# Optimization experiments

Hardware: AMD Instinct MI355X
Metric: run time of the kernel (lower is better)

Reference implementation:

```python
"""Four-layer conditioned hybrid decoder trunk.

Even layers: one combined input projection whose columns are split between a
Griffin recurrent block (width-4 causal depthwise conv + RG-LRU, GeLU gate
branch) and an xLSTM mLSTM matrix-memory block (chunkwise-parallel,
exponential input gate, sigmoid forget gate, running-max stabiliser). The two
head-group outputs are concatenated and mapped back by one output projection.
Odd layers: stick-breaking attention (no softmax, no positional encoding,
strictly causal), swept in 128-query blocks over the causal key prefix.
Every token mixer is followed by a SwiGLU FFN. Every sub-layer is pre-RMSNorm
with adaLN shift/scale/gate from the per-sequence conditioning vector c.

Inputs:  x (BATCH, SEQ, D_MODEL) float32, c (BATCH, D_MODEL) float32, weights.
Output:  (BATCH, SEQ, D_MODEL).
"""
import jax, jax.numpy as jnp
from jax import lax
import numpy as np

D_MODEL = 2048
BATCH = 2
SEQ = 4096
DEPTH = 4

MIX_WIDTH = D_MODEL
EPS = 1e-6
LRU_WIDTH = MIX_WIDTH // 2
LRU_BLOCKS = 8
LRU_BLOCK_W = LRU_WIDTH // LRU_BLOCKS
CONV_W = 4
LRU_C = 8.0
MLSTM_WIDTH = MIX_WIDTH // 2
MLSTM_HEADS = 4
MLSTM_DV = MLSTM_WIDTH // MLSTM_HEADS
MLSTM_DK = MLSTM_DV // 2
MLSTM_QK = MLSTM_HEADS * MLSTM_DK
MLSTM_CHUNK = 128
AB_IN = 2 * LRU_WIDTH + 2 * MLSTM_QK + 2 * MLSTM_WIDTH + 2 * MLSTM_HEADS
SB_HEADS = 16
SB_HEAD_DIM = MIX_WIDTH // SB_HEADS
SB_BLOCK = 128
FFN_HIDDEN = ((8 * D_MODEL // 3 + 255) // 256) * 256


def rmsnorm(x, g):
    xf = x.astype(jnp.float32)
    y = xf * lax.rsqrt(jnp.mean(xf * xf, axis=-1, keepdims=True) + EPS)
    return (y * g.astype(jnp.float32)).astype(x.dtype)


def causal_depthwise_conv(x, w, b):
    C = x.shape[-1]
    y = lax.conv_general_dilated(x, w[:, None, :], window_strides=(1,), padding=[(CONV_W - 1, 0)],
                                 dimension_numbers=("NWC", "WIO", "NWC"), feature_group_count=C)
    return y + b


def _linear_recurrence_combine(e1, e2):
    a1, b1 = e1
    a2, b2 = e2
    return a1 * a2, a2 * b1 + b2


def rglru(x, gate_w, gate_b, lam):
    B, S, _ = x.shape
    xb = x.reshape(B, S, LRU_BLOCKS, LRU_BLOCK_W)
    g = jnp.einsum("bsnd,gnde->gbsne", xb, gate_w).reshape(2, B, S, LRU_WIDTH) + gate_b[:, None, None, :]
    r = jax.nn.sigmoid(g[0])
    i = jax.nn.sigmoid(g[1])
    log_a = LRU_C * r * jax.nn.log_sigmoid(lam)
    a = jnp.exp(log_a)
    u = jnp.sqrt(-jnp.expm1(2.0 * log_a)) * (i * x)
    _, h = lax.associative_scan(_linear_recurrence_combine, (a, u), axis=1)
    return h


def mlstm_chunkwise(q, k, v, ig, fg):
    B, S, H, _ = q.shape
    L = MLSTM_CHUNK
    NC = S // L

    def chunks(t):
        t = t.reshape((B, NC, L, H) + t.shape[3:])
        return jnp.moveaxis(jnp.moveaxis(t, 1, 0), 3, 2)

    qc = chunks(q)
    kc = chunks(k * (MLSTM_DK ** -0.5))
    vc = chunks(v)
    lic = chunks(ig)
    lfc = chunks(jax.nn.log_sigmoid(fg))
    causal = jnp.tril(jnp.ones((L, L), dtype=bool))

    def step(carry, xs):
        C, n, m = carry
        qb, kb, vb, li, lf = xs
        bcum = jnp.cumsum(lf, axis=-1)
        Dm = jnp.where(causal, bcum[..., :, None] - bcum[..., None, :] + li[..., None, :], -jnp.inf)
        m_inter = bcum + m[..., None]
        m_t = jnp.maximum(m_inter, jnp.max(Dm, axis=-1))
        w_intra = jnp.exp(Dm - m_t[..., None])
        w_inter = jnp.exp(m_inter - m_t)
        s = jnp.einsum("bhtd,bhsd->bhts", qb, kb) * w_intra
        num = jnp.einsum("bhts,bhsv->bhtv", s, vb) + w_inter[..., None] * jnp.einsum("bhvd,bhtd->bhtv", C, qb)
        den = jnp.sum(s, axis=-1) + w_inter * jnp.einsum("bhd,bhtd->bht", n, qb)
        h = num / jnp.maximum(jnp.abs(den), jnp.exp(-m_t))[..., None]
        b_last = bcum[..., -1]
        gk = b_last[..., None] - bcum + li
        m_new = jnp.maximum(b_last + m, jnp.max(gk, axis=-1))
        decay = jnp.exp(b_last + m - m_new)
        wk = jnp.exp(gk - m_new[..., None])
        C_new = decay[..., None, None] * C + jnp.einsum("bhs,bhsv,bhsd->bhvd", wk, vb, kb)
        n_new = decay[..., None] * n + jnp.einsum("bhs,bhsd->bhd", wk, kb)
        return (C_new, n_new, m_new), h

    init = (jnp.zeros((B, H, MLSTM_DV, MLSTM_DK), jnp.float32),
            jnp.zeros((B, H, MLSTM_DK), jnp.float32),
            jnp.zeros((B, H), jnp.float32))
    _, hs = lax.scan(step, init, (qc, kc, vc, lic, lfc))
    return jnp.transpose(hs, (1, 0, 3, 2, 4)).reshape(B, S, H, MLSTM_DV)


def rglru_mlstm_mixer(h, w_in, w_out, conv_w, conv_b, gate_w, gate_b, lam, m_gate_b, m_norm_g):
    B, S, _ = h.shape
    f32 = jnp.float32
    proj = (h @ w_in).astype(f32)
    cuts = np.cumsum([LRU_WIDTH, LRU_WIDTH, MLSTM_QK, MLSTM_QK, MLSTM_WIDTH, MLSTM_WIDTH, MLSTM_HEADS])
    xa, ya, q, k, v, o, ig, fg = jnp.split(proj, cuts, axis=-1)
    xa = causal_depthwise_conv(xa, conv_w.astype(f32), conv_b.astype(f32))
    out_a = rglru(xa, gate_w.astype(f32), gate_b.astype(f32), lam.astype(f32)) * jax.nn.gelu(ya)
    mgb = m_gate_b.astype(f32)
    hb = mlstm_chunkwise(q.reshape(B, S, MLSTM_HEADS, MLSTM_DK), k.reshape(B, S, MLSTM_HEADS, MLSTM_DK),
                         v.reshape(B, S, MLSTM_HEADS, MLSTM_DV), ig + mgb[0], fg + mgb[1])
    hb = hb * lax.rsqrt(jnp.mean(hb * hb, axis=-1, keepdims=True) + EPS)
    hb = hb * m_norm_g.astype(f32).reshape(MLSTM_HEADS, MLSTM_DV)
    out_b = hb.reshape(B, S, MLSTM_WIDTH) * jax.nn.sigmoid(o)
    mix = jnp.concatenate([out_a, out_b], axis=-1).astype(h.dtype)
    return mix @ w_out


def _stick_breaking_block(qb, kp, vp, start):
    z = jnp.einsum("bhtd,bhsd->bhts", qb, kp) * (SB_HEAD_DIM ** -0.5)
    t_idx = start + jnp.arange(qb.shape[2])
    s_idx = jnp.arange(kp.shape[2])
    mask = s_idx[None, :] < t_idx[:, None]
    log_omb = jnp.where(mask, -jax.nn.softplus(z), 0.0)
    rev = lax.cumsum(log_omb, axis=3, reverse=True)
    log_A = jax.nn.log_sigmoid(z) + (rev - log_omb)
    A = jnp.where(mask, jnp.exp(log_A), 0.0)
    return jnp.einsum("bhts,bhsd->bhtd", A, vp)


def stick_breaking_mixer(h, w_qkv, w_out):
    B, S, _ = h.shape
    qkv = (h @ w_qkv).astype(jnp.float32).reshape(B, S, 3, SB_HEADS, SB_HEAD_DIM)
    qkv = jnp.transpose(qkv, (2, 0, 3, 1, 4))
    q, k, v = qkv[0], qkv[1], qkv[2]
    outs = []
    for start in range(0, S, SB_BLOCK):
        end = start + SB_BLOCK
        outs.append(_stick_breaking_block(q[:, :, start:end], k[:, :, :end], v[:, :, :end], start))
    o = jnp.concatenate(outs, axis=2)
    o = jnp.transpose(o, (0, 2, 1, 3)).reshape(B, S, SB_HEADS * SB_HEAD_DIM).astype(h.dtype)
    return o @ w_out


def swiglu(h, w1, w3, w2):
    return (jax.nn.silu(h @ w1) * (h @ w3)) @ w2


def setup_inputs(seed: int = 0) -> dict:
    key = jax.random.key(seed)
    ks = jax.random.split(key, 24)
    f32 = jnp.float32
    ne, no = (DEPTH + 1) // 2, DEPTH // 2

    def nrm(k, shape, scale):
        return jax.random.normal(k, shape, f32) * scale

    u = jax.random.uniform(ks[13], (ne, LRU_WIDTH), f32, 0.9, 0.999)
    mlstm_gate_b = jnp.stack([nrm(ks[14], (ne, MLSTM_HEADS), 0.1),
                              jax.random.uniform(ks[15], (ne, MLSTM_HEADS), f32, 3.0, 6.0)], axis=1)
    return {
        "x": nrm(ks[0], (BATCH, SEQ, D_MODEL), 1.0),
        "c": nrm(ks[1], (BATCH, D_MODEL), 1.0),
        "ada_w": nrm(ks[2], (DEPTH, 2, D_MODEL, 3 * D_MODEL), 0.5 * D_MODEL ** -0.5),
        "ada_b": nrm(ks[3], (DEPTH, 2, 3 * D_MODEL), 0.02),
        "norm_g": 1.0 + nrm(ks[4], (DEPTH, 2, D_MODEL), 0.02),
        "final_g": 1.0 + nrm(ks[5], (D_MODEL,), 0.02),
        "ffn_w1": nrm(ks[6], (DEPTH, D_MODEL, FFN_HIDDEN), D_MODEL ** -0.5),
        "ffn_w3": nrm(ks[7], (DEPTH, D_MODEL, FFN_HIDDEN), D_MODEL ** -0.5),
        "ffn_w2": nrm(ks[8], (DEPTH, FFN_HIDDEN, D_MODEL), FFN_HIDDEN ** -0.5),
        "ab_w_in": nrm(ks[9], (ne, D_MODEL, AB_IN), D_MODEL ** -0.5),
        "ab_w_out": nrm(ks[10], (ne, MIX_WIDTH, D_MODEL), MIX_WIDTH ** -0.5),
        "lru_conv_w": nrm(ks[11], (ne, CONV_W, LRU_WIDTH), CONV_W ** -0.5),
        "lru_conv_b": nrm(ks[12], (ne, LRU_WIDTH), 0.02),
        "lru_gate_w": nrm(ks[16], (ne, 2, LRU_BLOCKS, LRU_BLOCK_W, LRU_BLOCK_W), LRU_BLOCK_W ** -0.5),
        "lru_gate_b": nrm(ks[17], (ne, 2, LRU_WIDTH), 0.02),
        "lru_lambda": jnp.log(u) - jnp.log1p(-u),
        "mlstm_gate_b": mlstm_gate_b,
        "mlstm_norm_g": 1.0 + nrm(ks[18], (ne, MLSTM_WIDTH), 0.02),
        "sb_w_qkv": nrm(ks[19], (no, D_MODEL, 3 * SB_HEADS * SB_HEAD_DIM), D_MODEL ** -0.5),
        "sb_w_out": nrm(ks[20], (no, SB_HEADS * SB_HEAD_DIM, D_MODEL), (SB_HEADS * SB_HEAD_DIM) ** -0.5),
    }


def reference(x, c, ada_w, ada_b, norm_g, final_g, ffn_w1, ffn_w3, ffn_w2,
              ab_w_in, ab_w_out, lru_conv_w, lru_conv_b, lru_gate_w, lru_gate_b, lru_lambda,
              mlstm_gate_b, mlstm_norm_g, sb_w_qkv, sb_w_out):
    c_act = jax.nn.silu(c)
    for layer in range(DEPTH):
        j = layer // 2
        shift, scale, gate = jnp.split(c_act @ ada_w[layer, 0] + ada_b[layer, 0], 3, axis=-1)
        hn = rmsnorm(x, norm_g[layer, 0]) * (1.0 + scale[:, None, :]) + shift[:, None, :]
        if layer % 2 == 0:
            y = rglru_mlstm_mixer(hn, ab_w_in[j], ab_w_out[j], lru_conv_w[j], lru_conv_b[j],
                                  lru_gate_w[j], lru_gate_b[j], lru_lambda[j],
                                  mlstm_gate_b[j], mlstm_norm_g[j])
        else:
            y = stick_breaking_mixer(hn, sb_w_qkv[j], sb_w_out[j])
        x = x + gate[:, None, :] * y
        shift, scale, gate = jnp.split(c_act @ ada_w[layer, 1] + ada_b[layer, 1], 3, axis=-1)
        hn = rmsnorm(x, norm_g[layer, 1]) * (1.0 + scale[:, None, :]) + shift[:, None, :]
        x = x + gate[:, None, :] * swiglu(hn, ffn_w1[layer], ffn_w3[layer], ffn_w2[layer])
    return rmsnorm(x, final_g)
```

## Files before the change

kernel.hip:

```cpp
#define REPMASK 0
#include <hip/hip_runtime.h>
#include <cstdio>
#include <cstdint>

constexpr int NWAVES = 8;
constexpr int BATCH = 2, SEQ = 4096, DM = 2048, DEPTH = 4, M = BATCH * SEQ;
constexpr int LRU_W = 1024, NBLK = 8, BW = 128;
constexpr int MLW = 1024, MH = 4, DV = 256, DK = 128, MQK = 512, CH = 128, NCH = SEQ / CH;
constexpr int AB_IN = 5128, AB_IN_PAD = 5376;
constexpr int SBH = 16, SBD = 128;
constexpr int FF = 5632;
constexpr float EPS = 1e-6f;
constexpr float LOG2E = 1.4426950408889634f, LN2 = 0.6931471805599453f;

constexpr size_t MiB = 1u << 20;
constexpr size_t WS_CTL = 0, CTL_ZERO_BYTES = 1 * MiB;
constexpr size_t WS_MOD = 1 * MiB;
constexpr size_t WS_WABIN = 2 * MiB;
constexpr size_t WS_WABOUT = 44 * MiB;
constexpr size_t WS_WQKV = 60 * MiB;
constexpr size_t WS_WSBO = 108 * MiB;
constexpr size_t WS_W13 = 124 * MiB;
constexpr size_t WS_W2 = 300 * MiB;
constexpr size_t WS_HN = 388 * MiB;
constexpr size_t WS_P0 = 420 * MiB;
constexpr size_t WS_IG = 516 * MiB;
constexpr size_t WS_MIX = 517 * MiB;
constexpr size_t WS_ACT = 549 * MiB;
constexpr size_t WS_DC = 637 * MiB;
constexpr size_t WS_CIN = 669 * MiB;
constexpr size_t WS_SMALL = 685 * MiB;
constexpr size_t WS_HLOC = 686 * MiB;
constexpr size_t WS_PCUM = 718 * MiB;
constexpr size_t WS_AGG = 750 * MiB;
constexpr size_t WS_HTMP = 752 * MiB;
constexpr size_t WS_WGT = 784 * MiB;
constexpr size_t WS_CARRY = 785 * MiB;
constexpr size_t WS_END = 786 * MiB;
constexpr int CW_BAR = 4096;

constexpr int BIG_BYTES = 147456;
constexpr int MISC_OFF = BIG_BYTES;
constexpr int SM_OFF = BIG_BYTES + 1024;
constexpr int LDS_BYTES = 163840;

namespace pg8 {
#define PG8_LAS __attribute__((address_space(3)))
typedef unsigned short bf16_t;
typedef short bf16x8 __attribute__((ext_vector_type(8)));
typedef float f32x4 __attribute__((ext_vector_type(4)));
typedef unsigned u32x4 __attribute__((ext_vector_type(4)));
constexpr int BM = 256, BK = 64, HALF = 128, HTB = HALF * BK * 2  , STAGE_BYTES = 8 * HTB, NXCD = 8, WGM = 8;

__host__ __device__ __forceinline__ int lds_byte(int r, int c) { const int st = (r >> 4) * 2 + (c >> 5), rr = r & 15, cc = c & 31, ob = rr * 64 + cc * 2; return st * 1024 + (ob ^ (((ob >> 9) & 1) << 5)); }
__host__ __device__ __forceinline__ void stage_rc(int b, int& R, int& C) { const int st = b / 1024, sb = b % 1024, swz = sb ^ (((sb >> 9) & 1) << 5); R = (st >> 1) * 16 + swz / 64; C = (st & 1) * 32 + (swz % 64) / 2; }
__host__ __device__ __forceinline__ int perm32(int rho) { const int n = rho >> 4, i = rho & 15; return 8 * (i >> 2) + 4 * n + (i & 3); }

// ... 284 lines not shown

__device__ __forceinline__ XcdBarrier xcd_barrier_post(unsigned* bar, volatile LAS unsigned* st) {
    XcdBarrier b; b.bar = bar; b.x = xb_xcc_id(); b.st = st;
    if (threadIdx.x == 0) (void)xb_add(&bar[XB_XCNT(b.x)], 1u);
    return b;
}
__device__ __forceinline__ void xcd_barrier_complete(unsigned* bar, unsigned x, unsigned& nloc, unsigned& nx) {
    const unsigned G = gridDim.x * gridDim.y * gridDim.z;
    unsigned sum, cnt, mine, sp = 0u;
    for (;;) {
        sum = 0u; cnt = 0u; mine = 0u;
#pragma unroll
        for (unsigned j = 0; j < 16; ++j) { const unsigned c = xb_ld(&bar[XB_XCNT(j)]); sum += c; cnt += (c > 0u) ? 1u : 0u; mine = (j == x) ? c : mine; }
        if (sum == G) break;
        __builtin_amdgcn_s_sleep(1);
        if ((++sp & 255u) == 0u) { if (xb_ld(&bar[XB_TMO])) break; if (sp > XB_SPIN_CAP) { atomicAdd(&bar[XB_TMO], 1u); break; } }
    }
    nloc = mine > 0u ? mine : 1u; nx = cnt > 0u ? cnt : 1u;
}

__device__ __forceinline__ void xcd_barrier(const XcdBarrier& b) {
    asm volatile("s_waitcnt vmcnt(0)" ::: "memory");
    __syncthreads();
    if (threadIdx.x == 0) {
        unsigned* bar = b.bar;
        __builtin_amdgcn_s_waitcnt(0);
        unsigned nloc = b.st[0], nx = b.st[1];
        if (nloc == 0u) { xcd_barrier_complete(bar, b.x, nloc, nx); b.st[0] = nloc; b.st[1] = nx; }
        const unsigned old = xb_add(&bar[XB_XSUB(b.x)], 1u);
        const unsigned gen = old / nloc;
        if (old + 1u == (gen + 1u) * nloc) {
            __builtin_amdgcn_fence(__ATOMIC_RELEASE, "agent");
            asm volatile("s_waitcnt vmcnt(0)" ::: "memory");
            const unsigned og = xb_add(&bar[XB_TOP], 1u);
            const unsigned tg = og / nx;
            if (og + 1u == (tg + 1u) * nx) xb_add(&bar[XB_TOPGEN], 1u);
            else XB_SPIN(xb_ld(&bar[XB_TOPGEN]) == tg, bar);
            __builtin_amdgcn_fence(__ATOMIC_ACQUIRE, "agent");
            xb_add(&bar[XB_XGEN(b.x)], 1u);
            asm volatile("s_waitcnt vmcnt(0)" ::: "memory");
        } else {
            XB_SPIN(xb_ld(&bar[XB_XGEN(b.x)]) == gen, bar);
            __builtin_amdgcn_fence(__ATOMIC_ACQUIRE, "agent");
            asm volatile("s_waitcnt vmcnt(0)" ::: "memory");
        }
    }
    __syncthreads();
}


struct Args { const float* in[20]; float* out; unsigned char* ws; };
typedef const __attribute__((address_space(4))) Args* KArgs;

__device__ __forceinline__ void transpose_item(const float* W, int K, int N, bf16* WT, int mode, LAS float* scr, int item, int lane) {
    const int nblk = (N + 31) / 32, kb = item / nblk, nb = item % nblk, k0 = 64 * kb, n0 = 32 * nb;
    const int nn = n0 + (lane & 31); const bool ok = nn < N;
#pragma unroll 8
    for (int i = 0; i < 32; ++i) { const int kk = 2 * i + (lane >> 5); scr[kk * 33 + (lane & 31)] = ok ? W[(size_t)(k0 + kk) * N + nn] : 0.f; }
    LDS_WAIT(); asm volatile("" ::: "memory");
    const int c = lane & 7;
    int r0 = n0; if (mode) r0 = 256 * (n0 >> 7) + (n0 & 127) + (mode == 2 ? 128 : 0);
#pragma unroll
    for (int j = 0; j < 4; ++j) { const int n = (lane >> 3) + 8 * j; const LAS float* s = scr + (8 * c) * 33 + n;
        v4u o; o.x = pk2(s[0 * 33], s[1 * 33]); o.y = pk2(s[2 * 33], s[3 * 33]); o.z = pk2(s[4 * 33], s[5 * 33]); o.w = pk2(s[6 * 33], s[7 * 33]);
        if (n0 + n < N) *(GAS v4u*)(WT + (size_t)(r0 + n) * K + k0 + 8 * c) = o; }
    LDS_WAIT(); asm volatile("" ::: "memory");
}

__device__ __forceinline__ void transpose_item2(const float* W, int K, int N, bf16* WT, int mode, int item, int lane) {
    const int nblk = (N + 255) / 256, kb = item / nblk, nb = item % nblk, k0 = 32 * kb, n = 256 * nb + 4 * lane;
    if (n >= N) return;
    int r0 = n; if (mode) r0 = 256 * (n >> 7) + (n & 127) + (mode == 2 ? 128 : 0);
    const float* src = W + (size_t)k0 * N + n; bf16* dst = WT + (size_t)r0 * K + k0;
#pragma unroll
    for (int kk = 0; kk < 4; ++kk) {
        f32x4 v[8];
#pragma unroll
        for (int j = 0; j < 8; ++j) v[j] = *(const GAS f32x4*)(src + (size_t)(8 * kk + j) * N);
#pragma unroll
        for (int i = 0; i < 4; ++i) { v4u o; o.x = pk2(v[0][i], v[1][i]); o.y = pk2(v[2][i], v[3][i]); o.z = pk2(v[4][i], v[5][i]); o.w = pk2(v[6][i], v[7][i]); *(GAS v4u*)(dst + (size_t)i * K + 8 * kk) = o; }
    }
}

__device__ __forceinline__ void p0_prologue(KArgs args, LAS unsigned char* lds, int tid, int lane, int wave, int vcu, int G) {
    unsigned char* ws = args->ws;
    const int bx = blockIdx.x;
    if (bx < 192) {
        LAS float* cs = (LAS float*)lds;
        LAS float* red = (LAS float*)(lds + 16384);
        const float* c = args->in[1];
        for (int i = tid; i < 4096; i += 512) { const float v = c[i]; cs[i] = v / (1.f + __expf(-v)); }
        __syncthreads();
        const int mat = bx / 24, cg = bx % 24;
        const float* Wp = args->in[2] + (size_t)mat * 2048 * 6144 + cg * 256 + lane * 4;
        f32x4 a0 = {0.f, 0.f, 0.f, 0.f}, a1 = {0.f, 0.f, 0.f, 0.f};
        const int kbeg = wave * 256;
#pragma unroll 8
        for (int k = kbeg; k < kbeg + 256; ++k) { const f32x4 w = *(const GAS f32x4*)(Wp + (size_t)k * 6144); const float c0 = cs[k], c1 = cs[2048 + k]; a0 += c0 * w; a1 += c1 * w; }
        *(LAS f32x4*)(red + (wave * 2 + 0) * 256 + lane * 4) = a0; *(LAS f32x4*)(red + (wave * 2 + 1) * 256 + lane * 4) = a1;
        __syncthreads();
        { const int b = tid >> 8, col = tid & 255; float s = args->in[3][mat * 6144 + cg * 256 + col];
#pragma unroll
          for (int w = 0; w < 8; ++w) s += red[(w * 2 + b) * 256 + col];
          ((float*)(ws + WS_MOD))[(mat * 2 + b) * 6144 + cg * 256 + col] = s; }
        __syncthreads();
    }
    LAS float* scr = (LAS float*)(lds + wave * 16384);
    const int gw = vcu * NWAVES + wave, NGW = G * NWAVES;
    constexpr int I_ABIN = 32 * 161, I_SQ = 32 * 64, I_QKV = 32 * 192, I_W1 = 32 * 176, I_W2 = 88 * 64;
    constexpr int NITEMS = 2 * (I_ABIN + 2 * I_SQ + I_QKV) + 4 * (2 * I_W1 + I_W2) + 256;
    for (int it = gw; it < NITEMS; it += NGW) {
        int r = it;
        if (r < 2 * I_ABIN) { const int j = r / I_ABIN; transpose_item(args->in[9] + (size_t)j * 2048 * AB_IN, 2048, AB_IN, (bf16*)(ws + WS_WABIN) + (size_t)j * AB_IN_PAD * 2048, 0, scr, r % I_ABIN, lane); continue; } r -= 2 * I_ABIN;
        if (r < 2 * I_SQ) { const int j = r / I_SQ; transpose_item(args->in[10] + (size_t)j * 2048 * 2048, 2048, 2048, (bf16*)(ws + WS_WABOUT) + (size_t)j * 2048 * 2048, 0, scr, r % I_SQ, lane); continue; } r -= 2 * I_SQ;
        if (r < 2 * I_QKV) { const int j = r / I_QKV; transpose_item(args->in[18] + (size_t)j * 2048 * 6144, 2048, 6144, (bf16*)(ws + WS_WQKV) + (size_t)j * 6144 * 2048, 0, scr, r % I_QKV, lane); continue; } r -= 2 * I_QKV;
        if (r < 2 * I_SQ) { const int j = r / I_SQ; transpose_item(args->in[19] + (size_t)j * 2048 * 2048, 2048, 2048, (bf16*)(ws + WS_WSBO) + (size_t)j * 2048 * 2048, 0, scr, r % I_SQ, lane); continue; } r -= 2 * I_SQ;
        if (r < 4 * I_W1) { const int l = r / I_W1; transpose_item(args->in[6] + (size_t)l * 2048 * FF, 2048, FF, (bf16*)(ws + WS_W13) + (size_t)l * 2 * FF * 2048, 1, scr, r % I_W1, lane); continue; } r -= 4 * I_W1;
        if (r < 4 * I_W1) { const int l = r / I_W1; transpose_item(args->in[7] + (size_t)l * 2048 * FF, 2048, FF, (bf16*)(ws + WS_W13) + (size_t)l * 2 * FF * 2048, 2, scr, r % I_W1, lane); continue; } r -= 4 * I_W1;
        if (r < 4 * I_W2) { const int l = r / I_W2; transpose_item(args->in[8] + (size_t)l * FF * 2048, FF, 2048, (bf16*)(ws + WS_W2) + (size_t)l * 2048 * FF, 0, scr, r % I_W2, lane); continue; } r -= 4 * I_W2;
        { const int mat = r >> 3; transpose_item(args->in[13] + (size_t)mat * 16384, 128, 128, (bf16*)(ws + WS_WGT) + (size_t)mat * 16384, 0, scr, r & 7, lane); }
    }
}

__device__ __forceinline__ void norm_phase(const float* xin, const float* g, const float* mod  , bf16* HN, int lane, int gw, int NGW) {
    int curb = -1; f32x4 gs[8], sh[8];
    for (int row = gw; row < M; row += NGW) {
        const int b = row >= SEQ ? 1 : 0;
        if (b != curb) { curb = b;
#pragma unroll
            for (int j = 0; j < 8; ++j) { const int col = 4 * lane + 256 * j; const f32x4 gg = *(const GAS f32x4*)(g + col), sc = *(const GAS f32x4*)(mod + b * 6144 + 2048 + col); gs[j] = gg * (1.f + sc); sh[j] = *(const GAS f32x4*)(mod + b * 6144 + col); } }
        const GAS f32x4* xr = (const GAS f32x4*)(xin + (size_t)row * DM) + lane;
        f32x4 v[8]; float ss = 0.f;
#pragma unroll
        for (int j = 0; j < 8; ++j) { v[j] = xr[64 * j]; ss += (v[j].x * v[j].x + v[j].y * v[j].y) + (v[j].z * v[j].z + v[j].w * v[j].w); }
        const float rstd = 1.f / sqrtf(wave_sum(ss) * (1.f / DM) + EPS);
        GAS v2u* o8 = (GAS v2u*)(HN + (size_t)row * DM) + lane;
#pragma unroll
        for (int j = 0; j < 8; ++j) { const f32x4 y = v[j] * rstd * gs[j] + sh[j]; v2u w; w.x = pk2(y.x, y.y); w.y = pk2(y.z, y.w); o8[64 * j] = w; }
    }
}
__device__ __forceinline__ void final_norm_phase(const float* xin, const float* g, float* out, int lane, int gw, int NGW) {
    f32x4 gs[8];
#pragma unroll
    for (int j = 0; j < 8; ++j) gs[j] = *(const GAS f32x4*)(g + 4 * lane + 256 * j);
    for (int row = gw; row < M; row += NGW) {
        const GAS f32x4* xr = (const GAS f32x4*)(xin + (size_t)row * DM) + lane;
        f32x4 v[8]; float ss = 0.f;
#pragma unroll
        for (int j = 0; j < 8; ++j) { v[j] = xr[64 * j]; ss += (v[j].x * v[j].x + v[j].y * v[j].y) + (v[j].z * v[j].z + v[j].w * v[j].w); }
        const float rstd = 1.f / sqrtf(wave_sum(ss) * (1.f / DM) + EPS);
        GAS f32x4* o = (GAS f32x4*)(out + (size_t)row * DM) + lane;
#pragma unroll
        for (int j = 0; j < 8; ++j) o[64 * j] = v[j] * rstd * gs[j];
    }
}

struct MixP {
    const float *XA, *IG, *FG; const bf16 *YA, *Qm, *Km, *Vm, *Om; bf16* MIX;
    const float *conv_w, *conv_b, *gate_w, *gate_b, *lam, *mgb, *mng;
    float *DC, *DN, *NIN, *MLOC, *BLAST, *MIN, *HLOC, *PCUM, *AGGP, *AGGH, *HTMP; bf16* CIN;
};

__device__ __forceinline__ void mx1_rglru_unit(const MixP& P, LAS unsigned char* lds, int tid, int b, int n, int c) {
    LAS float* XC = (LAS float*)lds;
    LAS float* AS = (LAS float*)(lds + 65536);
    const int e = tid & 127, tg = tid >> 7, chn = n * 128 + e;
    const size_t rowbase = (size_t)b * SEQ; const int t0 = c * CH;
    {
        float w[4]; for (int j = 0; j < 4; ++j) w[j] = P.conv_w[j * LRU_W + chn];
        const float cb = P.conv_b[chn];
        for (int i = 0; i < 32; ++i) { const int tt = tg * 32 + i, t = t0 + tt; float acc = cb;
#pragma unroll
            for (int j = 0; j < 4; ++j) { const int ts = t - 3 + j; if (ts >= 0) acc += w[j] * P.XA[(rowbase + ts) * LRU_W + chn]; }
            XC[tt * 128 + e] = acc; }
// ... 477 lines not shown
        const float br = P.gate_b[chn], bi = P.gate_b[LRU_W + chn], ls8 = 8.f * LOG2E * logsigmoidf_(P.lam[chn]);
        float qa[4], qh[4];
#pragma unroll
        for (int m = 0; m < 4; ++m) { float A = 1.f, H = 0.f;
#pragma unroll
            for (int i = 0; i < 4; ++i) { const int r = 4 * m + i, tt = 32 * tb + 8 * m + 4 * hi + i;
                const float rg = sig_fast(ar[eb][r] + br), ig = sig_fast(ai[eb][r] + bi); const float a = __builtin_amdgcn_exp2f(rg * ls8); const float mult = __builtin_amdgcn_sqrtf(fmaxf(1.f - a * a, 0.f));
                const float u = mult * (ig * XC[tt * 128 + e]); H = a * H + u; A = A * a; ar[eb][r] = H; ai[eb][r] = A; }
            qa[m] = A; qh[m] = H; }
        float PA = 1.f, PH = 0.f;
#pragma unroll
        for (int m = 0; m < 4; ++m) { float ea, oa, eh_, oh; swap_pair(qa[m], ea, oa); swap_pair(qh[m], eh_, oh);
            const float pa_odd = ea * PA, ph_odd = ea * PH + eh_;
            const float ma = hi ? pa_odd : PA, mh = hi ? ph_odd : PH;
#pragma unroll
            for (int i = 0; i < 4; ++i) { const int r = 4 * m + i; ar[eb][r] += ai[eb][r] * mh; ai[eb][r] *= ma; }
            PA = oa * pa_odd; PH = oa * ph_odd + oh; }
        BA[eb] = PA; BH[eb] = PH;
        if (hi == 0) { s_agg[(tb * 128 + e) * 2] = PA; s_agg[(tb * 128 + e) * 2 + 1] = PH; }
    }
    __syncthreads();
#pragma unroll
    for (int eb = 0; eb < 2; ++eb) {
        const int e = 64 * eh + 32 * eb + r32, chn = n * 128 + e;
        float CA = 1.f, CHh = 0.f;
        for (int t2 = 0; t2 < tb; ++t2) { const float a = s_agg[(t2 * 128 + e) * 2], h = s_agg[(t2 * 128 + e) * 2 + 1]; CHh = a * CHh + h; CA = CA * a; }
#pragma unroll
        for (int r = 0; r < 16; ++r) { const int tt = 32 * tb + (r & 3) + 8 * (r >> 2) + 4 * hi; const size_t o = (rowbase + t0 + tt) * LRU_W + chn;
            P.HLOC[o] = ar[eb][r] + ai[eb][r] * CHh; P.PCUM[o] = ai[eb][r] * CA; }
        if (tb == 3 && hi == 0) { P.AGGP[(b * NCH + c) * LRU_W + chn] = BA[eb] * CA; P.AGGH[(b * NCH + c) * LRU_W + chn] = BA[eb] * CHh + BH[eb]; }
    }
    __syncthreads();
}

__device__ __forceinline__ void mx2_carry(const MixP& P, float* CARRY, int gtid, int NT) {
    const int g2 = NT - 1 - gtid;
    if (g2 < BATCH * LRU_W) { const int b = g2 >> 10, chn = g2 & 1023; float ap[NCH], ah[NCH];
#pragma unroll
        for (int c = 0; c < NCH; ++c) { const int o = (b * NCH + c) * LRU_W + chn; ap[c] = P.AGGP[o]; ah[c] = P.AGGH[o]; }
        float carry = 0.f;
#pragma unroll
        for (int c = 0; c < NCH; ++c) { CARRY[(b * NCH + c) * LRU_W + chn] = carry; carry = ap[c] * carry + ah[c]; } }
}
__device__ __forceinline__ void mx3_unit(const MixP& P, const float* CARRY, int tid, int b, int c, int tq) {
    typedef float f32x2v __attribute__((ext_vector_type(2)));
    const int chn = 2 * tid; const f32x2v cr = *(const GAS f32x2v*)(CARRY + (b * NCH + c) * LRU_W + chn);
    const size_t row0 = (size_t)b * SEQ + c * CH + tq * 32;
#pragma unroll 4
    for (int i = 0; i < 32; ++i) { const size_t row = row0 + i; const f32x2v h = *(const GAS f32x2v*)(P.HLOC + row * LRU_W + chn), p = *(const GAS f32x2v*)(P.PCUM + row * LRU_W + chn);
        const unsigned yy = *(const GAS unsigned*)(P.YA + row * LRU_W + chn);
        *(GAS unsigned*)(P.MIX + row * DM + chn) = pk2((h.x + p.x * cr.x) * gelu_tanh(bflo(yy)), (h.y + p.y * cr.y) * gelu_tanh(bfhi(yy))); }
}
}
#ifndef REPMASK
#define REPMASK 0
#endif
#define PHASE_REP(bit) for (int rep_ = 0; rep_ <= ((REPMASK >> (bit)) & 1); ++rep_)
#ifndef MX1R_UNIT
#define MX1R_UNIT rgl::mx1_unit
#endif
#ifndef MX1M_UNIT
#define MX1M_UNIT mls::mx1_unit
#endif
#ifndef MX3M_UNIT
#define MX3M_UNIT mls::mx3_unit
#endif

__device__ __forceinline__ KArgs fresh_args() { KArgs p = (KArgs)__builtin_amdgcn_kernarg_segment_ptr(); asm volatile("" : "+s"(p)); return p; }
__device__ __forceinline__ void fill_mixp(MixP& P, KArgs ap, unsigned char* ws, int j) {
    P.XA = (const float*)(ws + WS_P0); P.YA = (const bf16*)(ws + WS_P0 + 32 * MiB); P.Qm = (const bf16*)(ws + WS_P0 + 48 * MiB); P.Km = (const bf16*)(ws + WS_P0 + 56 * MiB);
    P.Vm = (const bf16*)(ws + WS_P0 + 64 * MiB); P.Om = (const bf16*)(ws + WS_P0 + 80 * MiB); P.IG = (const float*)(ws + WS_IG); P.FG = (const float*)(ws + WS_IG + 128 * 1024); P.MIX = (bf16*)(ws + WS_MIX);
    P.conv_w = ap->in[11] + (size_t)j * 4 * LRU_W; P.conv_b = ap->in[12] + (size_t)j * LRU_W; P.gate_w = ap->in[13] + (size_t)j * 2 * NBLK * BW * BW; P.gate_b = ap->in[14] + (size_t)j * 2 * LRU_W;
    P.lam = ap->in[15] + (size_t)j * LRU_W; P.mgb = ap->in[16] + (size_t)j * 2 * MH; P.mng = ap->in[17] + (size_t)j * MLW;
    P.DC = (float*)(ws + WS_DC); P.CIN = (bf16*)(ws + WS_CIN); P.DN = (float*)(ws + WS_SMALL); P.NIN = (float*)(ws + WS_SMALL + 128 * 1024); P.MLOC = (float*)(ws + WS_SMALL + 256 * 1024);
    P.BLAST = (float*)(ws + WS_SMALL + 257 * 1024); P.MIN = (float*)(ws + WS_SMALL + 258 * 1024); P.HLOC = (float*)(ws + WS_HLOC); P.PCUM = (float*)(ws + WS_PCUM);
    P.AGGP = (float*)(ws + WS_AGG); P.AGGH = (float*)(ws + WS_AGG + 256 * 1024); P.HTMP = (float*)(ws + WS_HTMP);
}
__global__ void __launch_bounds__(NWAVES * 64, 2) fwd_kernel(Args args) {
    extern __shared__ __attribute__((aligned(16))) unsigned char lds_raw[];
    LAS unsigned char* lds = (LAS unsigned char*)lds_raw;
    const int tid0 = threadIdx.x; const int wave_s = __builtin_amdgcn_readfirstlane(tid0 >> 6);
    const int G = gridDim.x, bx = blockIdx.x; const int vcu = (G % 8 == 0) ? (bx % 8) * (G / 8) + bx / 8 : bx;
    const int NGW = G * NWAVES;
#define FRESH() const int tid = fresh_tid(wave_s), lane = tid & 63, wave = __builtin_amdgcn_readfirstlane(tid >> 6), gw = vcu * NWAVES + wave; (void)lane; (void)gw; const KArgs ap = fresh_args(); unsigned char* const ws = ap->ws; (void)ws
    volatile LAS unsigned* MISC = (volatile LAS unsigned*)(lds + MISC_OFF);
    if (tid0 < 64) MISC[tid0] = 0u;
    __syncthreads();
    XcdBarrier bar = xcd_barrier_post((unsigned*)(args.ws + WS_CTL) + CW_BAR, MISC + 8);
#define GRID_BAR() do { XcdBarrier b2_ = bar; asm volatile("" : "+s"(b2_.x)); asm volatile("" : "+s"(b2_.bar)); xcd_barrier(b2_); } while (0)

PHASE_REP(0) {     { FRESH(); p0_prologue(ap, lds, tid, lane, wave, vcu, G); }
    GRID_BAR(); }

    for (int layer = 0; layer < DEPTH; ++layer) {
        const int j = layer >> 1;
PHASE_REP(1) {
        { FRESH(); norm_phase((layer == 0) ? ap->in[0] : ap->out, ap->in[4] + (size_t)(layer * 2 + 0) * DM, (const float*)(ws + WS_MOD) + (size_t)(layer * 2 + 0) * 2 * 6144, (bf16*)(ws + WS_HN), lane, gw, NGW); }
        GRID_BAR(); }
        if ((layer & 1) == 0) {
PHASE_REP(2) {
            { FRESH(); pg8::Gemm g{(const bf16*)(ws + WS_HN), (const bf16*)(ws + WS_WABIN) + (size_t)j * AB_IN_PAD * 2048, M, AB_IN_PAD, DM}; pg8::StaticOrder S; S.init(M, AB_IN_PAD, G, bx);
              pg8::EpiInProj E{(float*)(ws + WS_P0), (bf16*)(ws + WS_P0 + 32 * MiB), (bf16*)(ws + WS_P0 + 48 * MiB), (bf16*)(ws + WS_P0 + 56 * MiB), (bf16*)(ws + WS_P0 + 64 * MiB), (bf16*)(ws + WS_P0 + 80 * MiB),
                               (float*)(ws + WS_IG), (float*)(ws + WS_IG + 128 * 1024), 0.08838834764831845f};
              pg8::gemm_phase<pg8::EpiInProj, pg8::StaticOrder, PG8_ALIGN, PG8_SP2>(lds, g, S, E, tid); }
            GRID_BAR(); }
PHASE_REP(3) {
            { FRESH(); MixP P; fill_mixp(P, ap, ws, j);
              for (int u = vcu; u < 768; u += G) {
                if (u < 256) MX1M_UNIT(P, lds, tid, u >> 7, (u >> 5) & 3, u & 31);
                else { const int r = u - 256; MX1R_UNIT(P, (const bf16*)(ws + WS_WGT) + (size_t)j * 16 * 16384, lds, tid, r >> 8, (r >> 5) & 7, r & 31); }
            } }
            GRID_BAR(); }
PHASE_REP(4) {
            { FRESH(); MixP P; fill_mixp(P, ap, ws, j); mx2_mlstm(P, lds, tid, vcu * 512 + tid, G * 512); rgl::mx2_carry(P, (float*)(ws + WS_CARRY), vcu * 512 + tid, G * 512); }
            GRID_BAR(); }
PHASE_REP(5) {
            { FRESH(); MixP P; fill_mixp(P, ap, ws, j);
              for (int u = vcu; u < 512; u += G) {
                if (u < 256) MX3M_UNIT(P, lds, tid, u >> 7, (u >> 5) & 3, u & 31);
                else { const int r = u - 256; rgl::mx3_unit(P, (const float*)(ws + WS_CARRY), tid, r >> 7, (r >> 2) & 31, r & 3); }
            } }
            GRID_BAR(); }
        } else {
PHASE_REP(6) {
            { FRESH(); pg8::Gemm g{(const bf16*)(ws + WS_HN), (const bf16*)(ws + WS_WQKV) + (size_t)j * 6144 * 2048, M, 6144, DM}; pg8::StaticOrder S; S.init(M, 6144, G, bx);
              pg8::EpiBf16Split E{(bf16*)(ws + WS_P0), DM, DM, (size_t)M * DM, 0.08838834764831845f * LOG2E};
              pg8::gemm_phase<pg8::EpiBf16Split, pg8::StaticOrder, PG8_ALIGN, PG8_SP2>(lds, g, S, E, tid); }
            GRID_BAR(); }
PHASE_REP(7) {             { FRESH(); sba::attn_phase((const bf16*)(ws + WS_P0), (const bf16*)(ws + WS_P0) + (size_t)M * DM, (const bf16*)(ws + WS_P0) + (size_t)2 * M * DM, (bf16*)(ws + WS_MIX), lds, tid, vcu, G); }
            GRID_BAR(); }
        }
        { FRESH(); const bf16* Bt = ((layer & 1) == 0) ? (const bf16*)(ws + WS_WABOUT) + (size_t)j * 2048 * 2048 : (const bf16*)(ws + WS_WSBO) + (size_t)j * 2048 * 2048;
          pg8::Gemm g{(const bf16*)(ws + WS_MIX), Bt, M, DM, DM}; pg8::StaticOrder S; S.init(M, DM, G, bx);
          pg8::EpiResid E{(layer == 0) ? ap->in[0] : ap->out, ap->out, (const float*)(ws + WS_MOD) + (size_t)(layer * 2 + 0) * 2 * 6144 + 4096};
          pg8::gemm_phase<pg8::EpiResid, pg8::StaticOrder, PG8_ALIGN, PG8_SP2>(lds, g, S, E, tid); }
        GRID_BAR();
PHASE_REP(1) {
        { FRESH(); norm_phase(ap->out, ap->in[4] + (size_t)(layer * 2 + 1) * DM, (const float*)(ws + WS_MOD) + (size_t)(layer * 2 + 1) * 2 * 6144, (bf16*)(ws + WS_HN), lane, gw, NGW); }
        GRID_BAR(); }
PHASE_REP(8) {
        { FRESH(); pg8::Gemm g{(const bf16*)(ws + WS_HN), (const bf16*)(ws + WS_W13) + (size_t)layer * 2 * FF * 2048, M, 2 * FF, DM}; pg8::StaticOrder S; S.init(M, 2 * FF, G, bx);
          pg8::EpiSwiGLU E{(bf16*)(ws + WS_ACT)};
          pg8::gemm_phase<pg8::EpiSwiGLU, pg8::StaticOrder, PG8_ALIGN, PG8_SP2>(lds, g, S, E, tid); }
        GRID_BAR(); }
        { FRESH(); pg8::Gemm g{(const bf16*)(ws + WS_ACT), (const bf16*)(ws + WS_W2) + (size_t)layer * 2048 * FF, M, DM, FF}; pg8::StaticOrder S; S.init(M, DM, G, bx);
          pg8::EpiResid E{ap->out, ap->out, (const float*)(ws + WS_MOD) + (size_t)(layer * 2 + 1) * 2 * 6144 + 4096};
          pg8::gemm_phase<pg8::EpiResid, pg8::StaticOrder, PG8_ALIGN, PG8_SP2>(lds, g, S, E, tid); }
        GRID_BAR();
    }
    { FRESH(); final_norm_phase(ap->out, ap->in[5], ap->out, lane, gw, NGW); }
}

extern "C" void kernel_launch(void* const* d_in, const int* in_sizes, int n_in, void* d_out, int out_size, void* d_ws, size_t ws_size, hipStream_t stream) {
    static int grid = 0;
    if (grid == 0) {
        if (n_in != 20 || in_sizes[0] != M * DM || out_size != M * DM || ws_size < WS_END) { fprintf(stderr, "kernel_launch: unexpected shapes: n_in %d in0 %d out %d ws %zu (need %zu); nothing launched\n", n_in, n_in > 0 ? in_sizes[0] : -1, out_size, ws_size, (size_t)WS_END); grid = -1; return; }
        int dev = 0, cus = 0, per_cu = 0;
        if (hipGetDevice(&dev) != hipSuccess || hipDeviceGetAttribute(&cus, hipDeviceAttributeMultiprocessorCount, dev) != hipSuccess) { fprintf(stderr, "kernel_launch: device query failed\n"); grid = -1; return; }
        if (hipFuncSetAttribute((const void*)fwd_kernel, hipFuncAttributeMaxDynamicSharedMemorySize, LDS_BYTES) != hipSuccess) { fprintf(stderr, "kernel_launch: hipFuncSetAttribute failed\n"); grid = -1; return; }
        if (hipOccupancyMaxActiveBlocksPerMultiprocessor(&per_cu, (const void*)fwd_kernel, NWAVES * 64, LDS_BYTES) != hipSuccess || per_cu < 1)
            fprintf(stderr, "kernel_launch: note: occupancy query reports %d workgroups per CU\n", per_cu);
        (void)hipGetLastError();
        grid = cus;
    }
    if (grid < 0) return;
    if (hipMemsetAsync((char*)d_ws + WS_CTL, 0, CTL_ZERO_BYTES, stream) != hipSuccess) { fprintf(stderr, "kernel_launch: memset failed\n"); return; }
    Args a{};
    for (int i = 0; i < 20; ++i) a.in[i] = (const float*)d_in[i];
    a.out = (float*)d_out; a.ws = (unsigned char*)d_ws;
    hipLaunchKernelGGL(fwd_kernel, dim3(grid), dim3(NWAVES * 64), LDS_BYTES, stream, a);
    const hipError_t le = hipPeekAtLastError();
    if (le != hipSuccess) fprintf(stderr, "kernel_launch: launch failed: %s\n", hipGetErrorName(le));
}
```

Before: 4.288 ms.

## Defer per-layer weight conversion into idle CU slots of later GEMM phases

The prologue used to transpose and convert every layer's weights to bf16 before any compute. Now it converts only layer 0's weights. Later layers' conversion is spread into the tail of the in-projection and SwiGLU GEMM phases on high-index workgroups, with the remainder done before each layer's norm. The transpose tile also widens to 64x64 with vectorised f32x4 loads. This hides weight-conversion bandwidth behind GEMM tail imbalance, at the risk of slowing GEMM phases if those workgroups are not actually idle.

```diff
diff --git a/kernel.hip b/kernel.hip
--- a/kernel.hip
+++ b/kernel.hip
@@ -1,8 +1,11 @@
-#define REPMASK 0
 #include <hip/hip_runtime.h>
 #include <cstdio>
 #include <cstdint>
 
+#ifndef CONV_KA_V
+#define CONV_KA_V 2
+#define CONV_KB_V 2
+#endif
 constexpr int NWAVES = 8;
 constexpr int BATCH = 2, SEQ = 4096, DM = 2048, DEPTH = 4, M = BATCH * SEQ;
 constexpr int LRU_W = 1024, NBLK = 8, BW = 128;
@@ -393,35 +396,51 @@
 struct Args { const float* in[20]; float* out; unsigned char* ws; };
 typedef const __attribute__((address_space(4))) Args* KArgs;
 
+constexpr int TSCR = 17408;
 __device__ __forceinline__ void transpose_item(const float* W, int K, int N, bf16* WT, int mode, LAS float* scr, int item, int lane) {
-    const int nblk = (N + 31) / 32, kb = item / nblk, nb = item % nblk, k0 = 64 * kb, n0 = 32 * nb;
-    const int nn = n0 + (lane & 31); const bool ok = nn < N;
-#pragma unroll 8
-    for (int i = 0; i < 32; ++i) { const int kk = 2 * i + (lane >> 5); scr[kk * 33 + (lane & 31)] = ok ? W[(size_t)(k0 + kk) * N + nn] : 0.f; }
+    const int nblk = (N + 63) / 64, kb = item / nblk, nb = item % nblk, k0 = 64 * kb, n0 = 64 * nb;
+    const int kr = lane >> 4, nq = lane & 15, nn = n0 + 4 * nq; const bool ok = nn < N;
+    const float* src = W + (size_t)(k0 + kr) * N + nn;
+    f32x4 v[16];
+#pragma unroll
+    for (int i = 0; i < 16; ++i) v[i] = ok ? *(const GAS f32x4*)(src + (size_t)(4 * i) * N) : (f32x4){0.f, 0.f, 0.f, 0.f};
+#pragma unroll
+    for (int i = 0; i < 16; ++i) { LAS float* d = scr + (4 * i + kr) * 65 + 4 * nq; d[0] = v[i].x; d[1] = v[i].y; d[2] = v[i].z; d[3] = v[i].w; }
     LDS_WAIT(); asm volatile("" ::: "memory");
-    const int c = lane & 7;
+    const int c = lane & 7, nr = lane >> 3;
     int r0 = n0; if (mode) r0 = 256 * (n0 >> 7) + (n0 & 127) + (mode == 2 ? 128 : 0);
 #pragma unroll
-    for (int j = 0; j < 4; ++j) { const int n = (lane >> 3) + 8 * j; const LAS float* s = scr + (8 * c) * 33 + n;
-        v4u o; o.x = pk2(s[0 * 33], s[1 * 33]); o.y = pk2(s[2 * 33], s[3 * 33]); o.z = pk2(s[4 * 33], s[5 * 33]); o.w = pk2(s[6 * 33], s[7 * 33]);
+    for (int j = 0; j < 8; ++j) { const int n = nr + 8 * j; const LAS float* s = scr + (8 * c) * 65 + n;
+        v4u o; o.x = pk2(s[0 * 65], s[1 * 65]); o.y = pk2(s[2 * 65], s[3 * 65]); o.z = pk2(s[4 * 65], s[5 * 65]); o.w = pk2(s[6 * 65], s[7 * 65]);
         if (n0 + n < N) *(GAS v4u*)(WT + (size_t)(r0 + n) * K + k0 + 8 * c) = o; }
     LDS_WAIT(); asm volatile("" ::: "memory");
 }
 
-__device__ __forceinline__ void transpose_item2(const float* W, int K, int N, bf16* WT, int mode, int item, int lane) {
-    const int nblk = (N + 255) / 256, kb = item / nblk, nb = item % nblk, k0 = 32 * kb, n = 256 * nb + 4 * lane;
-    if (n >= N) return;
-    int r0 = n; if (mode) r0 = 256 * (n >> 7) + (n & 127) + (mode == 2 ? 128 : 0);
-    const float* src = W + (size_t)k0 * N + n; bf16* dst = WT + (size_t)r0 * K + k0;
-#pragma unroll
-    for (int kk = 0; kk < 4; ++kk) {
-        f32x4 v[8];
-#pragma unroll
-        for (int j = 0; j < 8; ++j) v[j] = *(const GAS f32x4*)(src + (size_t)(8 * kk + j) * N);
-#pragma unroll
-        for (int i = 0; i < 4; ++i) { v4u o; o.x = pk2(v[0][i], v[1][i]); o.y = pk2(v[2][i], v[3][i]); o.z = pk2(v[4][i], v[5][i]); o.w = pk2(v[6][i], v[7][i]); *(GAS v4u*)(dst + (size_t)i * K + 8 * kk) = o; }
-    }
-}
+constexpr int CI_ABIN = 32 * 81, CI_SQ = 32 * 32, CI_QKV = 32 * 96, CI_W1 = 32 * 88, CI_W2 = 88 * 32, CI_WG = 16 * 4;
+constexpr int CONV_EVEN = CI_ABIN + CI_WG + CI_SQ + 2 * CI_W1 + CI_W2, CONV_ODD = CI_QKV + CI_SQ + 2 * CI_W1 + CI_W2;
+constexpr int CONV_END0 = CONV_EVEN, CONV_END1 = CONV_END0 + CONV_ODD, CONV_END2 = CONV_END1 + CONV_EVEN, CONV_END3 = CONV_END2 + CONV_ODD, CONV_ITEMS = CONV_END3;
+__device__ __forceinline__ void conv_item(KArgs args, LAS float* scr, int it, int lane) {
+    unsigned char* ws = args->ws;
+    int layer = 0, r = it;
+    if (r >= CONV_END2) { layer = 3; r -= CONV_END2; } else if (r >= CONV_END1) { layer = 2; r -= CONV_END1; } else if (r >= CONV_END0) { layer = 1; r -= CONV_END0; }
+    const int j = layer >> 1;
+    if ((layer & 1) == 0) {
+        if (r < CI_ABIN) { transpose_item(args->in[9] + (size_t)j * 2048 * AB_IN, 2048, AB_IN, (bf16*)(ws + WS_WABIN) + (size_t)j * AB_IN_PAD * 2048, 0, scr, r, lane); return; } r -= CI_ABIN;
+        if (r < CI_WG) { const int mat = j * 16 + (r >> 2); transpose_item(args->in[13] + (size_t)mat * 16384, 128, 128, (bf16*)(ws + WS_WGT) + (size_t)mat * 16384, 0, scr, r & 3, lane); return; } r -= CI_WG;
+        if (r < CI_SQ) { transpose_item(args->in[10] + (size_t)j * 2048 * 2048, 2048, 2048, (bf16*)(ws + WS_WABOUT) + (size_t)j * 2048 * 2048, 0, scr, r, lane); return; } r -= CI_SQ;
+    } else {
+        if (r < CI_QKV) { transpose_item(args->in[18] + (size_t)j * 2048 * 6144, 2048, 6144, (bf16*)(ws + WS_WQKV) + (size_t)j * 6144 * 2048, 0, scr, r, lane); return; } r -= CI_QKV;
+        if (r < CI_SQ) { transpose_item(args->in[19] + (size_t)j * 2048 * 2048, 2048, 2048, (bf16*)(ws + WS_WSBO) + (size_t)j * 2048 * 2048, 0, scr, r, lane); return; } r -= CI_SQ;
+    }
+    if (r < CI_W1) { transpose_item(args->in[6] + (size_t)layer * 2048 * FF, 2048, FF, (bf16*)(ws + WS_W13) + (size_t)layer * 2 * FF * 2048, 1, scr, r, lane); return; } r -= CI_W1;
+    if (r < CI_W1) { transpose_item(args->in[7] + (size_t)layer * 2048 * FF, 2048, FF, (bf16*)(ws + WS_W13) + (size_t)layer * 2 * FF * 2048, 2, scr, r, lane); return; } r -= CI_W1;
+    transpose_item(args->in[8] + (size_t)layer * FF * 2048, FF, 2048, (bf16*)(ws + WS_W2) + (size_t)layer * 2048 * FF, 0, scr, r, lane);
+}
+__device__ __forceinline__ void conv_range(KArgs args, LAS unsigned char* lds, int lane, int wave, int first, int count, int widx, int nw) {
+    LAS float* scr = (LAS float*)(lds + wave * TSCR);
+    for (int i = widx; i < count; i += nw) conv_item(args, scr, first + i, lane);
+}
+constexpr int CONV_KA = CONV_KA_V, CONV_KB = CONV_KB_V, CONV_NA = 96 * 8 * CONV_KA, CONV_NB = 128 * 8 * CONV_KB;
 
 __device__ __forceinline__ void p0_prologue(KArgs args, LAS unsigned char* lds, int tid, int lane, int wave, int vcu, int G) {
     unsigned char* ws = args->ws;
@@ -446,21 +465,7 @@
           ((float*)(ws + WS_MOD))[(mat * 2 + b) * 6144 + cg * 256 + col] = s; }
         __syncthreads();
     }
-    LAS float* scr = (LAS float*)(lds + wave * 16384);
-    const int gw = vcu * NWAVES + wave, NGW = G * NWAVES;
-    constexpr int I_ABIN = 32 * 161, I_SQ = 32 * 64, I_QKV = 32 * 192, I_W1 = 32 * 176, I_W2 = 88 * 64;
-    constexpr int NITEMS = 2 * (I_ABIN + 2 * I_SQ + I_QKV) + 4 * (2 * I_W1 + I_W2) + 256;
-    for (int it = gw; it < NITEMS; it += NGW) {
-        int r = it;
-        if (r < 2 * I_ABIN) { const int j = r / I_ABIN; transpose_item(args->in[9] + (size_t)j * 2048 * AB_IN, 2048, AB_IN, (bf16*)(ws + WS_WABIN) + (size_t)j * AB_IN_PAD * 2048, 0, scr, r % I_ABIN, lane); continue; } r -= 2 * I_ABIN;
-        if (r < 2 * I_SQ) { const int j = r / I_SQ; transpose_item(args->in[10] + (size_t)j * 2048 * 2048, 2048, 2048, (bf16*)(ws + WS_WABOUT) + (size_t)j * 2048 * 2048, 0, scr, r % I_SQ, lane); continue; } r -= 2 * I_SQ;
-        if (r < 2 * I_QKV) { const int j = r / I_QKV; transpose_item(args->in[18] + (size_t)j * 2048 * 6144, 2048, 6144, (bf16*)(ws + WS_WQKV) + (size_t)j * 6144 * 2048, 0, scr, r % I_QKV, lane); continue; } r -= 2 * I_QKV;
-        if (r < 2 * I_SQ) { const int j = r / I_SQ; transpose_item(args->in[19] + (size_t)j * 2048 * 2048, 2048, 2048, (bf16*)(ws + WS_WSBO) + (size_t)j * 2048 * 2048, 0, scr, r % I_SQ, lane); continue; } r -= 2 * I_SQ;
-        if (r < 4 * I_W1) { const int l = r / I_W1; transpose_item(args->in[6] + (size_t)l * 2048 * FF, 2048, FF, (bf16*)(ws + WS_W13) + (size_t)l * 2 * FF * 2048, 1, scr, r % I_W1, lane); continue; } r -= 4 * I_W1;
-        if (r < 4 * I_W1) { const int l = r / I_W1; transpose_item(args->in[7] + (size_t)l * 2048 * FF, 2048, FF, (bf16*)(ws + WS_W13) + (size_t)l * 2 * FF * 2048, 2, scr, r % I_W1, lane); continue; } r -= 4 * I_W1;
-        if (r < 4 * I_W2) { const int l = r / I_W2; transpose_item(args->in[8] + (size_t)l * FF * 2048, FF, 2048, (bf16*)(ws + WS_W2) + (size_t)l * 2048 * FF, 0, scr, r % I_W2, lane); continue; } r -= 4 * I_W2;
-        { const int mat = r >> 3; transpose_item(args->in[13] + (size_t)mat * 16384, 128, 128, (bf16*)(ws + WS_WGT) + (size_t)mat * 16384, 0, scr, r & 7, lane); }
-    }
+    conv_range(args, lds, lane, wave, 0, CONV_END0, vcu * NWAVES + wave, G * NWAVES);
 }
 
 __device__ __forceinline__ void norm_phase(const float* xin, const float* g, const float* mod  , bf16* HN, int lane, int gw, int NGW) {
@@ -1044,6 +1049,9 @@
         *(GAS unsigned*)(P.MIX + row * DM + chn) = pk2((h.x + p.x * cr.x) * gelu_tanh(bflo(yy)), (h.y + p.y * cr.y) * gelu_tanh(bfhi(yy))); }
 }
 }
+#ifndef IDLE_TICKS
+#define IDLE_TICKS 3500u
+#endif
 #ifndef REPMASK
 #define REPMASK 0
 #endif
@@ -1087,14 +1095,19 @@
     for (int layer = 0; layer < DEPTH; ++layer) {
         const int j = layer >> 1;
 PHASE_REP(1) {
-        { FRESH(); norm_phase((layer == 0) ? ap->in[0] : ap->out, ap->in[4] + (size_t)(layer * 2 + 0) * DM, (const float*)(ws + WS_MOD) + (size_t)(layer * 2 + 0) * 2 * 6144, (bf16*)(ws + WS_HN), lane, gw, NGW); }
+        { FRESH(); const int na_ = (G == 256) ? CONV_NA : 0, nb_ = (G == 256) ? CONV_NB : 0;
+          if (layer == 1) conv_range(ap, lds, lane, wave, CONV_END0 + na_ + nb_, CONV_END1 - (CONV_END0 + na_ + nb_), gw, NGW);
+          if (layer == 2) conv_range(ap, lds, lane, wave, CONV_END1 + nb_, CONV_END2 - (CONV_END1 + nb_), gw, NGW);
+          if (layer == 3) conv_range(ap, lds, lane, wave, CONV_END2 + na_ + nb_, CONV_END3 - (CONV_END2 + na_ + nb_), gw, NGW);
+          norm_phase((layer == 0) ? ap->in[0] : ap->out, ap->in[4] + (size_t)(layer * 2 + 0) * DM, (const float*)(ws + WS_MOD) + (size_t)(layer * 2 + 0) * 2 * 6144, (bf16*)(ws + WS_HN), lane, gw, NGW); }
         GRID_BAR(); }
         if ((layer & 1) == 0) {
 PHASE_REP(2) {
             { FRESH(); pg8::Gemm g{(const bf16*)(ws + WS_HN), (const bf16*)(ws + WS_WABIN) + (size_t)j * AB_IN_PAD * 2048, M, AB_IN_PAD, DM}; pg8::StaticOrder S; S.init(M, AB_IN_PAD, G, bx);
               pg8::EpiInProj E{(float*)(ws + WS_P0), (bf16*)(ws + WS_P0 + 32 * MiB), (bf16*)(ws + WS_P0 + 48 * MiB), (bf16*)(ws + WS_P0 + 56 * MiB), (bf16*)(ws + WS_P0 + 64 * MiB), (bf16*)(ws + WS_P0 + 80 * MiB),
                                (float*)(ws + WS_IG), (float*)(ws + WS_IG + 128 * 1024), 0.08838834764831845f};
-              pg8::gemm_phase<pg8::EpiInProj, pg8::StaticOrder, PG8_ALIGN, PG8_SP2>(lds, g, S, E, tid); }
+              pg8::gemm_phase<pg8::EpiInProj, pg8::StaticOrder, PG8_ALIGN, PG8_SP2>(lds, g, S, E, tid);
+              if (G == 256 && bx >= 160) conv_range(ap, lds, lane, wave, (layer == 0 ? CONV_END0 : CONV_END2), CONV_NA, (bx - 160) * NWAVES + wave, 96 * NWAVES); }
             GRID_BAR(); }
 PHASE_REP(3) {
             { FRESH(); MixP P; fill_mixp(P, ap, ws, j);
@@ -1133,7 +1146,8 @@
 PHASE_REP(8) {
         { FRESH(); pg8::Gemm g{(const bf16*)(ws + WS_HN), (const bf16*)(ws + WS_W13) + (size_t)layer * 2 * FF * 2048, M, 2 * FF, DM}; pg8::StaticOrder S; S.init(M, 2 * FF, G, bx);
           pg8::EpiSwiGLU E{(bf16*)(ws + WS_ACT)};
-          pg8::gemm_phase<pg8::EpiSwiGLU, pg8::StaticOrder, PG8_ALIGN, PG8_SP2>(lds, g, S, E, tid); }
+          pg8::gemm_phase<pg8::EpiSwiGLU, pg8::StaticOrder, PG8_ALIGN, PG8_SP2>(lds, g, S, E, tid);
+          if (G == 256 && bx >= 128 && layer < 3) conv_range(ap, lds, lane, wave, (layer == 0 ? CONV_END0 + CONV_NA : (layer == 1 ? CONV_END1 : CONV_END2 + CONV_NA)), CONV_NB, (bx - 128) * NWAVES + wave, 128 * NWAVES); }
         GRID_BAR(); }
         { FRESH(); pg8::Gemm g{(const bf16*)(ws + WS_ACT), (const bf16*)(ws + WS_W2) + (size_t)layer * 2048 * FF, M, DM, FF}; pg8::StaticOrder S; S.init(M, DM, G, bx);
           pg8::EpiResid E{ap->out, ap->out, (const float*)(ws + WS_MOD) + (size_t)(layer * 2 + 1) * 2 * 6144 + 4096};
```

Measured after the change: 4.215 ms. About the same (-1.7%).
